# Performance work log

Hardware: AMD Instinct MI355X
Metric: run time of the kernel (lower is better)

Reference implementation:

```python
"""Hybrid decoder trunk: DEPTH post-norm (DeepNorm) layers, each a single gated-parallel mixer sub-layer.

Inputs:
  x              (BATCH, SEQ, D_MODEL)           residual stream
  w_in           (DEPTH, D_MODEL, IN_WIDTH)      single combined input projection
  b_in           (DEPTH, IN_WIDTH)
  attn_sinks     (DEPTH, N_Q_HEADS)              learned per-head sink logits
  gmlp_ln_g/b    (DEPTH, GMLP_WIDTH)             LayerNorm on the gMLP v-half
  w_spatial      (DEPTH, GMLP_GROUPS, CHUNK, CHUNK) per-group position mixing (causally masked)
  b_spatial      (DEPTH, GMLP_GROUPS, CHUNK)     per-position spatial bias
  w_branch_attn  (DEPTH, ATTN_WIDTH, D_MODEL)    attention branch -> D_MODEL
  w_branch_gmlp  (DEPTH, GMLP_WIDTH, D_MODEL)    gMLP branch -> D_MODEL
  w_out, b_out   (DEPTH, D_MODEL, D_MODEL), (DEPTH, D_MODEL)  single output projection
  ln_g, ln_b     (DEPTH, D_MODEL)                post-norm LayerNorm
Output: (BATCH, SEQ, D_MODEL)
"""
import jax, jax.numpy as jnp
from jax import lax
import numpy as np

D_MODEL = 1024
BATCH = 16
SEQ = 2048
DEPTH = 4

N_Q_HEADS = 8
N_KV_HEADS = 2
HEAD_DIM = 64
ATTN_WIDTH = N_Q_HEADS * HEAD_DIM
KV_WIDTH = N_KV_HEADS * HEAD_DIM
WINDOW = 128
ATTN_BLOCK = 128
GMLP_GROUPS = 4
GMLP_GROUP_DIM = 128
GMLP_WIDTH = GMLP_GROUPS * GMLP_GROUP_DIM
CHUNK = 128
SPLITS = (ATTN_WIDTH, KV_WIDTH, KV_WIDTH, ATTN_WIDTH,
          GMLP_WIDTH, GMLP_WIDTH, GMLP_WIDTH, D_MODEL, D_MODEL)
IN_WIDTH = sum(SPLITS)
ALPHA = (2 * DEPTH) ** 0.25
BETA = (8 * DEPTH) ** -0.25
LN_EPS = 1e-5


def layer_norm(x, g, b):
    xf = x.astype(jnp.float32)
    mu = xf.mean(-1, keepdims=True)
    var = jnp.square(xf - mu).mean(-1, keepdims=True)
    y = (xf - mu) * lax.rsqrt(var + LN_EPS)
    return (y * g.astype(jnp.float32) + b.astype(jnp.float32)).astype(x.dtype)


def alibi_slopes():
    h = jnp.arange(N_Q_HEADS, dtype=jnp.float32)
    return jnp.exp2(-8.0 * (h + 1.0) / N_Q_HEADS)


def split_columns(h):
    offs = [int(o) for o in np.cumsum(SPLITS)[:-1]]
    return jnp.split(h, offs, axis=-1)


def sliding_window_attention(q, k, v, sinks):
    """q: (B,S,Hq,Dh); k,v: (B,S,Hkv,Dh); sinks: (Hq,). Causal window WINDOW, banded blocks."""
    B, S = q.shape[0], q.shape[1]
    nb = S // ATTN_BLOCK
    grp = N_Q_HEADS // N_KV_HEADS
    qb = q.reshape(B, nb, ATTN_BLOCK, N_KV_HEADS, grp, HEAD_DIM)

    def band(t):
        tb = t.reshape(B, nb, ATTN_BLOCK, N_KV_HEADS, HEAD_DIM)
        prev = jnp.pad(tb, ((0, 0), (1, 0), (0, 0), (0, 0), (0, 0)))[:, :-1]
        return jnp.concatenate([prev, tb], axis=2)

    kb, vb = band(k), band(v)
    scores = jnp.einsum('bnqhgd,bnkhd->bnhgqk', qb, kb).astype(jnp.float32) * (HEAD_DIM ** -0.5)
    qi = jnp.arange(ATTN_BLOCK)[:, None]
    kj = jnp.arange(2 * ATTN_BLOCK)[None, :]
    dist = qi + ATTN_BLOCK - kj
    blk = jnp.arange(nb)[:, None, None]
    key_pos = blk * ATTN_BLOCK + qi - dist
    valid = (dist >= 0) & (dist < WINDOW) & (key_pos >= 0)
    slopes = alibi_slopes().reshape(N_KV_HEADS, grp)
    scores = scores - slopes[:, :, None, None] * dist.astype(jnp.float32)
    scores = jnp.where(valid[None, :, None, None], scores, -jnp.inf)
    sink = sinks.astype(jnp.float32).reshape(N_KV_HEADS, grp)[None, None, :, :, None, None]
    m = jnp.maximum(scores.max(-1, keepdims=True), sink)
    p = jnp.exp(scores - m)
    denom = p.sum(-1, keepdims=True) + jnp.exp(sink - m)
    out = jnp.einsum('bnhgqk,bnkhd->bnqhgd', (p / denom).astype(v.dtype), vb)
    return out.reshape(B, S, ATTN_WIDTH)


def chunked_spatial_gating(u, v, ln_g, ln_b, w_s, b_s):
    """u, v: (B,S,GMLP_WIDTH); w_s: (G,CHUNK,CHUNK); b_s: (G,CHUNK). Returns u * (W_s LN(v) + b)."""
    B, S = v.shape[0], v.shape[1]
    nc = S // CHUNK
    vn = layer_norm(v, ln_g, ln_b).reshape(B, nc, CHUNK, GMLP_GROUPS, GMLP_GROUP_DIM)
    causal = jnp.tril(jnp.ones((CHUNK, CHUNK), dtype=bool))
    w = jnp.where(causal[None], w_s, jnp.zeros_like(w_s))
    mixed = jnp.einsum('gts,bcsgd->bctgd', w, vn) + b_s.T[None, None, :, :, None]
    return u * mixed.reshape(B, S, GMLP_WIDTH)


def setup_inputs(seed: int = 0) -> dict:
    key = jax.random.key(seed)
    ks = jax.random.split(key, 16)
    f32 = jnp.float32
    x = jax.random.normal(ks[0], (BATCH, SEQ, D_MODEL), f32)
    w_in = jax.random.normal(ks[1], (DEPTH, D_MODEL, IN_WIDTH), f32) * D_MODEL ** -0.5
    b_in = jax.random.normal(ks[2], (DEPTH, IN_WIDTH), f32) * 0.02
    attn_sinks = jax.random.normal(ks[3], (DEPTH, N_Q_HEADS), f32) * 0.5
    gmlp_ln_g = 1.0 + 0.02 * jax.random.normal(ks[4], (DEPTH, GMLP_WIDTH), f32)
    gmlp_ln_b = 0.02 * jax.random.normal(ks[5], (DEPTH, GMLP_WIDTH), f32)
    w_spatial = jax.random.normal(ks[6], (DEPTH, GMLP_GROUPS, CHUNK, CHUNK), f32) * (0.5 * CHUNK ** -0.5)
    b_spatial = 1.0 + 0.02 * jax.random.normal(ks[7], (DEPTH, GMLP_GROUPS, CHUNK), f32)
    w_branch_attn = jax.random.normal(ks[8], (DEPTH, ATTN_WIDTH, D_MODEL), f32) * (ATTN_WIDTH ** -0.5 * BETA)
    w_branch_gmlp = jax.random.normal(ks[9], (DEPTH, GMLP_WIDTH, D_MODEL), f32) * (GMLP_WIDTH ** -0.5 * BETA)
    w_out = jax.random.normal(ks[10], (DEPTH, D_MODEL, D_MODEL), f32) * (D_MODEL ** -0.5 * BETA)
    b_out = 0.02 * jax.random.normal(ks[11], (DEPTH, D_MODEL), f32)
    ln_g = 1.0 + 0.02 * jax.random.normal(ks[12], (DEPTH, D_MODEL), f32)
    ln_b = 0.02 * jax.random.normal(ks[13], (DEPTH, D_MODEL), f32)
    return {"x": x, "w_in": w_in, "b_in": b_in, "attn_sinks": attn_sinks,
            "gmlp_ln_g": gmlp_ln_g, "gmlp_ln_b": gmlp_ln_b,
            "w_spatial": w_spatial, "b_spatial": b_spatial,
            "w_branch_attn": w_branch_attn, "w_branch_gmlp": w_branch_gmlp,
            "w_out": w_out, "b_out": b_out, "ln_g": ln_g, "ln_b": ln_b}


def reference(x, w_in, b_in, attn_sinks, gmlp_ln_g, gmlp_ln_b, w_spatial, b_spatial,
              w_branch_attn, w_branch_gmlp, w_out, b_out, ln_g, ln_b):
    B, S = x.shape[0], x.shape[1]
    for l in range(DEPTH):
        h = jnp.einsum('bsd,de->bse', x, w_in[l]) + b_in[l]
        q, k, v, z_a, u_g, v_g, z_g, g_a, g_g = split_columns(h)
        y_a = sliding_window_attention(q.reshape(B, S, N_Q_HEADS, HEAD_DIM),
                                       k.reshape(B, S, N_KV_HEADS, HEAD_DIM),
                                       v.reshape(B, S, N_KV_HEADS, HEAD_DIM),
                                       attn_sinks[l]) * jax.nn.silu(z_a)
        y_g = chunked_spatial_gating(jax.nn.gelu(u_g, approximate=False),
                                     jax.nn.gelu(v_g, approximate=False),
                                     gmlp_ln_g[l], gmlp_ln_b[l],
                                     w_spatial[l], b_spatial[l]) * jax.nn.silu(z_g)
        br_a = jnp.einsum('bse,ed->bsd', y_a, w_branch_attn[l])
        br_g = jnp.einsum('bse,ed->bsd', y_g, w_branch_gmlp[l])
        merged = jax.nn.sigmoid(g_a) * br_a + jax.nn.sigmoid(g_g) * br_g
        out = jnp.einsum('bsd,de->bse', merged, w_out[l]) + b_out[l]
        x = layer_norm(ALPHA * x + out, ln_g[l], ln_b[l])
    return x
```

## Files before the change

### kernel.hip

```cpp
#include <hip/hip_runtime.h>
#include <hip/hip_cooperative_groups.h>
#include <cstdio>
#include <cstdint>
namespace cg = cooperative_groups;

#define LAS __attribute__((address_space(3)))
typedef unsigned short bf16_t;
typedef short bf16x8 __attribute__((ext_vector_type(8)));
typedef short s16x4 __attribute__((ext_vector_type(4)));
typedef float f32x4 __attribute__((ext_vector_type(4)));
typedef float f32x2 __attribute__((ext_vector_type(2)));
typedef unsigned u32x4 __attribute__((ext_vector_type(4)));
typedef unsigned u32x2 __attribute__((ext_vector_type(2)));

constexpr int MROWS = 32768, DM = 1024, NIN = 4864, DEPTH = 4;
constexpr int C_Q = 0, C_K = 512, C_V = 640, C_ZA = 768, C_U = 1280, C_VG = 1792, C_ZG = 2304, C_GA = 2816, C_GG = 3840;
constexpr float ALPHA = 1.6817928305074290f;
constexpr float LN_EPS = 1e-5f;
constexpr size_t MiB = 1u << 20;
constexpr size_t WS_WIN = 0, WS_WBR = 38 * MiB, WS_WOUT = 46 * MiB, WS_WSP = 54 * MiB, WS_CTL = 55 * MiB, WS_XB = 56 * MiB, WS_Y = 120 * MiB, WS_H = 184 * MiB, WS_END = 488 * MiB;
constexpr int LDS_BYTES = 147456;

typedef __bf16 bf16x2_t __attribute__((ext_vector_type(2)));
__device__ __forceinline__ unsigned cvt_pk_bf16(float lo, float hi) { const f32x2 v = (f32x2){lo, hi}; const bf16x2_t r = __builtin_convertvector(v, bf16x2_t); return __builtin_bit_cast(unsigned, r); }
// ... 108 lines not shown
#pragma unroll
        for (int bj = 0; bj < 2; ++bj)
#pragma unroll
            for (int n = 0; n < 2; ++n) bv[bj][n] = *(const f32x4*)(bias + col0 + bj * HALF + n * 16);
#pragma unroll
        for (int ai = 0; ai < 2; ++ai)
#pragma unroll
            for (int m = 0; m < 4; ++m) { const size_t off = (size_t)(row0 + ai * HALF + m * 16) * DM + col0;
#pragma unroll
                for (int bj = 0; bj < 2; ++bj)
#pragma unroll
                    for (int n = 0; n < 2; ++n) { const f32x4 xv = *(const f32x4*)(xin + off + bj * HALF + n * 16);
                        *(f32x4*)(R + off + bj * HALF + n * 16) = xv * ALPHA + acc[ai][bj][m][n] + bv[bj][n]; }
                asm volatile("" ::: "memory"); }
    }
};

template <class Epi>
__device__ __forceinline__ void gemm_phase(LAS unsigned char* lds, const Gemm g, const Order& S, const Epi& E) {
    int tid_ = threadIdx.x; asm volatile("" : "+v"(tid_));
    const int tid = tid_, wid = __builtin_amdgcn_readfirstlane(tid >> 6), lane = tid & 63, wr = wid >> 2, wc = wid & 3, fr = lane & 15, fq = lane >> 4;
    const int K = g.K, nt = K / BK;
    unsigned voffA[2], voffB[2];
#pragma unroll
    for (int i = 0; i < 2; ++i) { int R, C; stage_rc(tid * 16 + i * 8192, R, C); const int Rb = Epi::PERM ? ((R & ~31) + perm32(R & 31)) : R;
        voffA[i] = (unsigned)(R * g.lda + C) * 2u; voffB[i] = (unsigned)(Rb * g.ldb + C) * 2u; }
    const size_t kstep = (size_t)(BK * 2);
    const size_t hstepA = (size_t)HALF * g.lda * 2, hstepB = (size_t)HALF * g.ldb * 2;
    const size_t tstepA = 2 * hstepA, tstepB = 2 * hstepB, khstep = (size_t)K * 2;
    const unsigned ldsw = (unsigned)wid * 1024u;
    const int aoff = lds_byte(wr * 64 + fr, fq * 8), boff = lds_byte(wc * 32 + fr, fq * 8);
#define PG8_SA(b, h) (((b) * 2 + (h)) * HTB)
#define PG8_SB(b, h) ((4 + (b) * 2 + (h)) * HTB)
#define PG8_STAGE(bufoff, gbase, voff) do { _Pragma("unroll") for (int _i = 0; _i < 2; ++_i) \
        __builtin_amdgcn_global_load_lds((const unsigned*)((const char*)(gbase) + (voff)[_i]), (LAS unsigned*)(lds + (bufoff) + ldsw + _i * 8192), 16, 0, 0); } while (0)
#define PG8_LDA(dst, b, h) do { _Pragma("unroll") for (int m = 0; m < 4; ++m) _Pragma("unroll") for (int k = 0; k < 2; ++k) dst[m][k] = *(const LAS bf16x8*)(lds + PG8_SA(b, h) + aoff + m * 2048 + k * 1024); } while (0)
#define PG8_LDB(dst, b, h) do { _Pragma("unroll") for (int n = 0; n < 2; ++n) _Pragma("unroll") for (int k = 0; k < 2; ++k) dst[n][k] = *(const LAS bf16x8*)(lds + PG8_SB(b, h) + boff + n * 2048 + k * 1024); } while (0)
#define PG8_MMA(ai, bj, At, Bt) do { __builtin_amdgcn_s_setprio(1); _Pragma("unroll") for (int m = 0; m < 4; ++m) _Pragma("unroll") for (int n = 0; n < 2; ++n) _Pragma("unroll") for (int k = 0; k < 2; ++k) \
        acc[ai][bj][m][n] = __builtin_amdgcn_mfma_f32_16x16x32_bf16(Bt[n][k], At[m][k], acc[ai][bj][m][n], 0, 0, 0); __builtin_amdgcn_s_setprio(0); } while (0)
#define PG8_WAIT_V(n) asm volatile("s_waitcnt vmcnt(" #n ")" ::: "memory")
#define PG8_WAIT_L(n) asm volatile("s_waitcnt lgkmcnt(" #n ")" ::: "memory")
#define PG8_BAR __builtin_amdgcn_s_barrier()
#define PG8_SCHED __builtin_amdgcn_sched_barrier(0)
    Unit cur, nxt; int ui = 0;
    if (!S.next(0, cur)) return;
    Acc acc;
#pragma unroll
    for (int a = 0; a < 2; ++a)
#pragma unroll
        for (int b = 0; b < 2; ++b)
#pragma unroll
            for (int m = 0; m < 4; ++m)
#pragma unroll
                for (int n = 0; n < 2; ++n) acc[a][b][m][n] = (f32x4){0.f, 0.f, 0.f, 0.f};
    bf16x8 At[4][2], B0[2][2], B1[2][2];
    const char* cA = (const char*)g.A + (size_t)cur.pm * tstepA + (size_t)cur.kh * khstep; const char* cB = (const char*)g.Bt + (size_t)cur.pn * tstepB + (size_t)cur.kh * khstep;
    PG8_STAGE(PG8_SB(0, 0), cB, voffB); PG8_STAGE(PG8_SB(0, 1), cB + hstepB, voffB); PG8_STAGE(PG8_SA(0, 0), cA, voffA); PG8_STAGE(PG8_SA(0, 1), cA + hstepA, voffA);
    if (wr == 1) PG8_BAR;
    PG8_WAIT_V(2); PG8_BAR;
    PG8_STAGE(PG8_SB(1, 0), cB + kstep, voffB); PG8_STAGE(PG8_SA(1, 0), cA + kstep, voffA); PG8_STAGE(PG8_SB(1, 1), cB + hstepB + kstep, voffB);
    PG8_WAIT_V(6); PG8_BAR;
    for (;;) {
        const bool has_next = S.next(ui + 1, nxt);
        const char* nA = has_next ? (const char*)g.A + (size_t)nxt.pm * tstepA + (size_t)nxt.kh * khstep : cA;
        const char* nB = has_next ? (const char*)g.Bt + (size_t)nxt.pn * tstepB + (size_t)nxt.kh * khstep : cB;
        for (int t = 0; t < nt; t += 2) {
            const bool last = (t == nt - 2);
            const char* a1 = cA + (size_t)(t + 1) * kstep;
            const char* a2 = last ? nA : cA + (size_t)(t + 2) * kstep; const char* b2 = last ? nB : cB + (size_t)(t + 2) * kstep;
            const char* a3 = a2 + kstep; const char* b3 = b2 + kstep;
            PG8_LDB(B0, 0, 0); PG8_LDB(B1, 0, 1); PG8_SCHED; PG8_LDA(At, 0, 0); PG8_STAGE(PG8_SA(1, 1), a1 + hstepA, voffA);
            PG8_WAIT_V(8); PG8_WAIT_L(0); PG8_BAR; PG8_MMA(0, 0, At, B0); PG8_MMA(0, 1, At, B1); PG8_BAR; PG8_SCHED;
            PG8_LDA(At, 0, 1); PG8_STAGE(PG8_SB(0, 0), b2, voffB); PG8_STAGE(PG8_SB(0, 1), b2 + hstepB, voffB); PG8_STAGE(PG8_SA(0, 0), a2, voffA);
            PG8_WAIT_V(8); PG8_WAIT_L(0); PG8_BAR; PG8_MMA(1, 0, At, B0); PG8_MMA(1, 1, At, B1); PG8_BAR; PG8_SCHED;
            PG8_LDB(B0, 1, 0); PG8_LDB(B1, 1, 1); PG8_SCHED; PG8_LDA(At, 1, 0); PG8_STAGE(PG8_SA(0, 1), a2 + hstepA, voffA);
            PG8_WAIT_V(8); PG8_WAIT_L(0); PG8_BAR; PG8_MMA(0, 0, At, B0); PG8_MMA(0, 1, At, B1); PG8_BAR; PG8_SCHED;
            PG8_LDA(At, 1, 1); PG8_STAGE(PG8_SB(1, 0), b3, voffB); PG8_STAGE(PG8_SB(1, 1), b3 + hstepB, voffB); PG8_STAGE(PG8_SA(1, 0), a3, voffA);
            PG8_WAIT_V(8); PG8_WAIT_L(0); PG8_BAR; PG8_MMA(1, 0, At, B0); PG8_MMA(1, 1, At, B1); PG8_BAR; PG8_SCHED;
        }
        if (wr == 0) PG8_BAR;
        E(acc, cur, wr, wc, fr, fq);
        if (!has_next) break;
        if (!E.keep(cur)) {
#pragma unroll
            for (int a = 0; a < 2; ++a)
#pragma unroll
                for (int b = 0; b < 2; ++b)
#pragma unroll
                    for (int m = 0; m < 4; ++m)
#pragma unroll
                        for (int n = 0; n < 2; ++n) acc[a][b][m][n] = (f32x4){0.f, 0.f, 0.f, 0.f};
        }
        cur = nxt; cA = nA; cB = nB; ++ui;
        if (wr == 1) PG8_BAR;
    }
    PG8_WAIT_V(0);
    PG8_BAR;
#undef PG8_SA
#undef PG8_SB
#undef PG8_STAGE
#undef PG8_LDA
#undef PG8_LDB
#undef PG8_MMA
#undef PG8_WAIT_V
#undef PG8_WAIT_L
#undef PG8_BAR
#undef PG8_SCHED
}
}

#define MFMA16(a, b, c) __builtin_amdgcn_mfma_f32_16x16x32_bf16((a), (b), (c), 0, 0, 0)

__device__ __forceinline__ unsigned f2bf(float f) { unsigned u = __float_as_uint(f); return (u + 0x7fffu + ((u >> 16) & 1u)) >> 16; }
__device__ __forceinline__ unsigned pk2(float lo, float hi) { return f2bf(lo) | (f2bf(hi) << 16); }
__device__ __forceinline__ void transpose_item(const float* W, int N, bf16_t* WT, int ldo, int col_off, LAS float* scr, int item, int lane) {
    const int nblk = N / 32, kb = item / nblk, nb = item % nblk, k0 = 64 * kb, n0 = 32 * nb;
#pragma unroll 8
    for (int i = 0; i < 32; ++i) { const int kk = 2 * i + (lane >> 5); scr[kk * 33 + (lane & 31)] = W[(size_t)(k0 + kk) * N + n0 + (lane & 31)]; }
    asm volatile("s_waitcnt lgkmcnt(0)" ::: "memory");
    const int c = lane & 7;
#pragma unroll
    for (int j = 0; j < 4; ++j) { const int n = (lane >> 3) + 8 * j; const LAS float* s = scr + (8 * c) * 33 + n;
        u32x4 o; o.x = pk2(s[0 * 33], s[1 * 33]); o.y = pk2(s[2 * 33], s[3 * 33]); o.z = pk2(s[4 * 33], s[5 * 33]); o.w = pk2(s[6 * 33], s[7 * 33]);
        *(u32x4*)(WT + (size_t)(n0 + n) * ldo + col_off + k0 + 8 * c) = o; }
    asm volatile("s_waitcnt lgkmcnt(0)" ::: "memory");
}

struct Params { const float* in[14]; float* out; unsigned char* ws; };

__device__ __forceinline__ void prologue_phase(const Params& p, LAS unsigned char* lds, int G, int vcu) {
    const int tid = threadIdx.x, wid = tid >> 6, lane = tid & 63;
    LAS float* scr = (LAS float*)(lds + wid * 16384);
    const int gw = vcu * 8 + wid, NGW = G * 8;
    bf16_t* WIN = (bf16_t*)(p.ws + WS_WIN); bf16_t* WBR = (bf16_t*)(p.ws + WS_WBR); bf16_t* WOUT = (bf16_t*)(p.ws + WS_WOUT);
    constexpr int I_IN = 16 * 152, I_BR = 8 * 32, I_OUT = 16 * 32, I_L = I_IN + 2 * I_BR + I_OUT;
    for (int it = gw; it < DEPTH * I_L; it += NGW) {
        const int l = it / I_L; int r = it % I_L;
        if (r < I_IN) { transpose_item(p.in[1] + (size_t)l * DM * NIN, NIN, WIN + (size_t)l * NIN * DM, DM, 0, scr, r, lane); continue; } r -= I_IN;
        if (r < I_BR) { transpose_item(p.in[8] + (size_t)l * 512 * DM, DM, WBR + (size_t)l * DM * DM, DM, 0, scr, r, lane); continue; } r -= I_BR;
        if (r < I_BR) { transpose_item(p.in[9] + (size_t)l * 512 * DM, DM, WBR + (size_t)l * DM * DM, DM, 512, scr, r, lane); continue; } r -= I_BR;
        transpose_item(p.in[10] + (size_t)l * DM * DM, DM, WOUT + (size_t)l * DM * DM, DM, 0, scr, r, lane);
    }
    const size_t gt = (size_t)vcu * 512 + tid, NGT = (size_t)G * 512;
    const f32x4* x4 = (const f32x4*)p.in[0]; u32x4* xb = (u32x4*)(p.ws + WS_XB);
    for (size_t i = gt; i < (size_t)MROWS * DM / 8; i += NGT) { const f32x4 a = x4[2 * i], b = x4[2 * i + 1];
        u32x4 o; o.x = pk2(a[0], a[1]); o.y = pk2(a[2], a[3]); o.z = pk2(b[0], b[1]); o.w = pk2(b[2], b[3]); xb[i] = o; }
    bf16_t* WSP = (bf16_t*)(p.ws + WS_WSP);
    for (size_t i = gt; i < (size_t)DEPTH * 4 * 128 * 128; i += NGT) { const int s = (int)(i & 127), t = (int)((i >> 7) & 127); WSP[i] = (bf16_t)(s <= t ? f2bf(p.in[6][i]) : 0u); }
}

constexpr int KL_PITCH = 144, KL_HEAD = 256 * KL_PITCH, VT_OFF = 2 * KL_HEAD, VT_PITCH = 528, VT_HEAD = 64 * VT_PITCH, VN_PITCH = 1032;
static_assert(VT_OFF + 2 * VT_HEAD <= LDS_BYTES && 128 * VN_PITCH <= LDS_BYTES, "LDS map");

__device__ __forceinline__ void mixer_phase(LAS unsigned char* lds, const bf16_t* H, bf16_t* Y, const bf16_t* Wsp, const float* sinks, const float* lng, const float* lnb, const float* bsp, int G, int vcu) {
    int tid_ = threadIdx.x; asm volatile("" : "+v"(tid_));
    const int tid = tid_, wid = __builtin_amdgcn_readfirstlane(tid >> 6), lane = tid & 63, fr = lane & 15, fq = lane >> 4;
    for (int item = vcu; item < MROWS / 128; item += G) {
        const int blk = item & 15; const size_t row0 = (size_t)item * 128;
#pragma unroll
        for (int j = 0; j < 8; ++j) { const int idx = tid + 512 * j, chunk = idx & 7, key = (idx >> 3) & 255, hk = idx >> 11;
            u32x4 v = (u32x4){0u, 0u, 0u, 0u};
            if (blk > 0 || key >= 128) v = *(const u32x4*)(H + (row0 + key - 128) * NIN + C_K + hk * 64 + chunk * 8);
            *(LAS u32x4*)(lds + hk * KL_HEAD + key * KL_PITCH + chunk * 16) = v; }
#pragma unroll
        for (int j = 0; j < 4; ++j) { const int idx = tid + 512 * j, kp = idx & 127, dc = (idx >> 7) & 7, hk = idx >> 10;
            u32x4 v0 = (u32x4){0u, 0u, 0u, 0u}, v1 = v0;
            if (blk > 0 || kp >= 64) { const bf16_t* src = H + (row0 + 2 * kp - 128) * NIN + C_V + hk * 64 + dc * 8; v0 = *(const u32x4*)src; v1 = *(const u32x4*)(src + NIN); }
            LAS unsigned char* dst = lds + VT_OFF + hk * VT_HEAD + (dc * 8) * VT_PITCH + kp * 4;
            *(LAS unsigned*)(dst + 0 * VT_PITCH) = (v0.x & 0xffffu) | (v1.x << 16); *(LAS unsigned*)(dst + 1 * VT_PITCH) = (v0.x >> 16) | (v1.x & 0xffff0000u);
            *(LAS unsigned*)(dst + 2 * VT_PITCH) = (v0.y & 0xffffu) | (v1.y << 16); *(LAS unsigned*)(dst + 3 * VT_PITCH) = (v0.y >> 16) | (v1.y & 0xffff0000u);
            *(LAS unsigned*)(dst + 4 * VT_PITCH) = (v0.z & 0xffffu) | (v1.z << 16); *(LAS unsigned*)(dst + 5 * VT_PITCH) = (v0.z >> 16) | (v1.z & 0xffff0000u);
            *(LAS unsigned*)(dst + 6 * VT_PITCH) = (v0.w & 0xffffu) | (v1.w << 16); *(LAS unsigned*)(dst + 7 * VT_PITCH) = (v0.w >> 16) | (v1.w & 0xffff0000u); }
        __syncthreads();
        {
            const int a = wid, st = a < 6 ? a : 6, qi = 16 * a + fr;
            const bf16_t* hrow = H + (row0 + qi) * NIN;
#pragma unroll 1
            for (int h = 0; h < 8; ++h) {
                const int hk = h >> 2;
                bf16x8 Qf[2]; Qf[0] = *(const bf16x8*)(hrow + C_Q + h * 64 + fq * 8); Qf[1] = *(const bf16x8*)(hrow + C_Q + h * 64 + 32 + fq * 8);
                f32x4 sc[10];
                const LAS unsigned char* kb = lds + hk * KL_HEAD + (16 * st + fr) * KL_PITCH + fq * 16;
#pragma unroll
                for (int t = 0; t < 10; ++t) { sc[t] = (f32x4){0.f, 0.f, 0.f, 0.f};
#pragma unroll
                    for (int ks = 0; ks < 2; ++ks) { const bf16x8 Kf = *(const LAS bf16x8*)(kb + t * 16 * KL_PITCH + ks * 64); sc[t] = MFMA16(Kf, Qf[ks], sc[t]); }
                    if ((t & 3) == 3) asm volatile("" ::: "memory"); }
                const float slope = exp2f(-(float)(h + 1)), sink = sinks[h];
                int dbase = qi + 128 - 16 * st - 4 * fq; asm volatile("" : "+v"(dbase));
                float mx = -INFINITY;
#pragma unroll
                for (int t = 0; t < 10; ++t)
#pragma unroll
                    for (int i = 0; i < 4; ++i) { const int dist = dbase - (16 * t + i), kj = qi + 128 - dist;
                        const bool valid = dist >= 0 && dist < 128 && (blk > 0 || kj >= 128);
                        const float v = valid ? sc[t][i] * 0.125f - slope * (float)dist : -INFINITY; sc[t][i] = v; mx = fmaxf(mx, v); }
                mx = fmaxf(mx, shx(mx, 16, lane)); mx = fmaxf(mx, shx(mx, 32, lane)); mx = fmaxf(mx, sink);
                float sum = 0.f;
#pragma unroll
                for (int t = 0; t < 10; ++t)
#pragma unroll
                    for (int i = 0; i < 4; ++i) { const float pv = __expf(sc[t][i] - mx); sc[t][i] = pv; sum += pv; }
                sum += shx(sum, 16, lane); sum += shx(sum, 32, lane);
                const float inv = 1.0f / (sum + __expf(sink - mx));
                f32x4 o[4];
#pragma unroll
                for (int dt = 0; dt < 4; ++dt) o[dt] = (f32x4){0.f, 0.f, 0.f, 0.f};
                const LAS unsigned char* vb = lds + VT_OFF + hk * VT_HEAD + fr * VT_PITCH + (16 * st + 4 * fq) * 2;
#pragma unroll
                for (int u = 0; u < 5; ++u) {
                    u32x4 pw; pw.x = cvt_pk_bf16(sc[2 * u][0], sc[2 * u][1]); pw.y = cvt_pk_bf16(sc[2 * u][2], sc[2 * u][3]);
                    pw.z = cvt_pk_bf16(sc[2 * u + 1][0], sc[2 * u + 1][1]); pw.w = cvt_pk_bf16(sc[2 * u + 1][2], sc[2 * u + 1][3]);
                    const bf16x8 Pf = __builtin_bit_cast(bf16x8, pw);
#pragma unroll
                    for (int dt = 0; dt < 4; ++dt) { const LAS unsigned char* ad = vb + dt * 16 * VT_PITCH + u * 64;
                        const s16x4 lo = *(const LAS s16x4*)ad, hi = *(const LAS s16x4*)(ad + 32);
                        const bf16x8 Vf = __builtin_shufflevector(lo, hi, 0, 1, 2, 3, 4, 5, 6, 7);
                        o[dt] = MFMA16(Vf, Pf, o[dt]); }
                    asm volatile("" ::: "memory"); }
#pragma unroll
                for (int dt = 0; dt < 4; ++dt) { const int col = h * 64 + 16 * dt + 4 * fq;
                    const u32x2 z = *(const u32x2*)(hrow + C_ZA + col);
                    u32x2 w; w.x = cvt_pk_bf16(o[dt][0] * inv * bf_lo(z.x), o[dt][1] * inv * bf_hi(z.x)); w.y = cvt_pk_bf16(o[dt][2] * inv * bf_lo(z.y), o[dt][3] * inv * bf_hi(z.y));
                    *(u32x2*)(Y + (row0 + qi) * DM + col) = w; }
            }
        }
        __syncthreads();
        {
            float gg[8], bb[8];
#pragma unroll
            for (int e = 0; e < 8; ++e) { gg[e] = lng[8 * lane + e]; bb[e] = lnb[8 * lane + e]; }
#pragma unroll 2
            for (int rr = 0; rr < 16; ++rr) { const int s = 16 * wid + rr;
                const u32x4 w = *(const u32x4*)(H + (row0 + s) * NIN + C_VG + 8 * lane);
                float x[8] = {bf_lo(w.x), bf_hi(w.x), bf_lo(w.y), bf_hi(w.y), bf_lo(w.z), bf_hi(w.z), bf_lo(w.w), bf_hi(w.w)};
                float sm = 0.f;
#pragma unroll
                for (int e = 0; e < 8; ++e) sm += x[e];
                const float mean = wave_sum(sm, lane) * (1.0f / 512.0f); float sq = 0.f;
#pragma unroll
                for (int e = 0; e < 8; ++e) { x[e] -= mean; sq += x[e] * x[e]; }
                const float rstd = rsqrtf(wave_sum(sq, lane) * (1.0f / 512.0f) + LN_EPS);
#pragma unroll
                for (int e = 0; e < 8; ++e) x[e] = x[e] * rstd * gg[e] + bb[e];
                u32x2 o0, o1; o0.x = cvt_pk_bf16(x[0], x[1]); o0.y = cvt_pk_bf16(x[2], x[3]); o1.x = cvt_pk_bf16(x[4], x[5]); o1.y = cvt_pk_bf16(x[6], x[7]);
                LAS unsigned char* dst = lds + s * VN_PITCH + lane * 16;
                *(LAS u32x2*)dst = o0; *(LAS u32x2*)(dst + 8) = o1; }
        }
        __syncthreads();
        {
            const int g = wid >> 1, dh = wid & 1, cbase = g * 128 + 64 * dh;
            const bf16_t* wg = Wsp + (size_t)g * 128 * 128;
#pragma unroll 1
            for (int dt = 0; dt < 4; ++dt) {
                bf16x8 Vn[4];
#pragma unroll
                for (int ks = 0; ks < 4; ++ks) { const LAS bf16_t* src = (const LAS bf16_t*)(lds + (32 * ks + 8 * fq) * VN_PITCH) + cbase + 16 * dt + fr;
#pragma unroll
                    for (int j = 0; j < 8; ++j) Vn[ks][j] = (short)src[j * (VN_PITCH / 2)]; }
                const int cc = cbase + 16 * dt + 4 * fq;
#pragma unroll 1
                for (int tt = 0; tt < 8; ++tt) {
                    f32x4 acc = (f32x4){0.f, 0.f, 0.f, 0.f};
                    const bf16_t* wrow = wg + (16 * tt + fr) * 128 + 8 * fq;
#pragma unroll
                    for (int ks = 0; ks < 4; ++ks) if (ks <= tt / 2) { const bf16x8 Wf = *(const bf16x8*)(wrow + 32 * ks); acc = MFMA16(Vn[ks], Wf, acc); }
                    const int t = 16 * tt + fr; const float bs = bsp[g * 128 + t];
                    const bf16_t* hrow = H + (row0 + t) * NIN;
                    const u32x2 uu = *(const u32x2*)(hrow + C_U + cc), zz = *(const u32x2*)(hrow + C_ZG + cc);
                    u32x2 w; w.x = cvt_pk_bf16(bf_lo(uu.x) * (acc[0] + bs) * bf_lo(zz.x), bf_hi(uu.x) * (acc[1] + bs) * bf_hi(zz.x));
                    w.y = cvt_pk_bf16(bf_lo(uu.y) * (acc[2] + bs) * bf_lo(zz.y), bf_hi(uu.y) * (acc[3] + bs) * bf_hi(zz.y));
                    *(u32x2*)(Y + (row0 + t) * DM + 512 + cc) = w;
                }
            }
        }
        __syncthreads();
    }
}

__device__ __forceinline__ void ln_phase(float* R, bf16_t* XB, const float* g, const float* b, int G, int vcu, bool write_bf) {
    int tid_ = threadIdx.x; asm volatile("" : "+v"(tid_));
    const int tid = tid_, wid = tid >> 6, lane = tid & 63;
    f32x4 gv[4], bv[4];
#pragma unroll
    for (int j = 0; j < 4; ++j) { gv[j] = ((const f32x4*)g)[lane + 64 * j]; bv[j] = ((const f32x4*)b)[lane + 64 * j]; }
    for (int m = vcu * 8 + wid; m < MROWS; m += G * 8) {
        f32x4* xr = (f32x4*)(R + (size_t)m * DM) + lane;
        f32x4 v[4]; float s = 0.f;
#pragma unroll
        for (int j = 0; j < 4; ++j) { v[j] = xr[64 * j]; s += (v[j][0] + v[j][1]) + (v[j][2] + v[j][3]); }
        const float mean = wave_sum(s, lane) * (1.f / DM); float s2 = 0.f;
#pragma unroll
        for (int j = 0; j < 4; ++j) { v[j] = v[j] - mean; s2 += (v[j][0] * v[j][0] + v[j][1] * v[j][1]) + (v[j][2] * v[j][2] + v[j][3] * v[j][3]); }
        const float rstd = rsqrtf(wave_sum(s2, lane) * (1.f / DM) + LN_EPS);
        u32x2* o8 = (u32x2*)(XB + (size_t)m * DM) + lane;
#pragma unroll
        for (int j = 0; j < 4; ++j) { const f32x4 y = v[j] * rstd * gv[j] + bv[j]; xr[64 * j] = y;
            if (write_bf) { u32x2 w; w.x = cvt_pk_bf16(y[0], y[1]); w.y = cvt_pk_bf16(y[2], y[3]); o8[64 * j] = w; } }
    }
}

#define XB_TMO      128
#define XB_XCNT(j)  (256  + 64 * (j))
#define XB_XSUB(j)  (1280 + 64 * (j))
#define XB_XGEN(j)  (2304 + 64 * (j))
#define XB_TOP      3328
#define XB_TOPGEN   3392
#define XCD_BAR_WORDS 3456
#define XB_SPIN_CAP (1u << 18)
__device__ __forceinline__ unsigned xb_ld(unsigned* p)              { return __hip_atomic_load(p, __ATOMIC_RELAXED, __HIP_MEMORY_SCOPE_AGENT); }
__device__ __forceinline__ unsigned xb_add(unsigned* p, unsigned v) { return __hip_atomic_fetch_add(p, v, __ATOMIC_RELAXED, __HIP_MEMORY_SCOPE_AGENT); }
__device__ __forceinline__ unsigned xb_xcc_id() { return (unsigned)__builtin_amdgcn_s_getreg((3 << 11) | 20) & 0xFu; }
#define XB_SPIN(cond, bar) do { unsigned _sp = 0; while (cond) { __builtin_amdgcn_s_sleep(1); \
    if ((++_sp & 255u) == 0u) { if (xb_ld(&(bar)[XB_TMO])) break; if (_sp > XB_SPIN_CAP) { atomicAdd(&(bar)[XB_TMO], 1u); break; } } } } while (0)
struct XcdBarrier { unsigned* bar; unsigned x; volatile LAS unsigned* st; };
__device__ __forceinline__ XcdBarrier xcd_barrier_post(unsigned* bar, volatile LAS unsigned* st) {
    XcdBarrier b; b.bar = bar; b.x = xb_xcc_id(); b.st = st;
    if (threadIdx.x == 0) (void)xb_add(&bar[XB_XCNT(b.x)], 1u);
    return b;
}
__device__ __forceinline__ void xcd_barrier_complete(unsigned* bar, unsigned x, unsigned& nloc, unsigned& nx) {
    const unsigned G = gridDim.x * gridDim.y * gridDim.z;
    unsigned sum, cnt, mine, sp = 0u;
    for (;;) {
        sum = 0u; cnt = 0u; mine = 0u;
#pragma unroll
        for (unsigned j = 0; j < 16; ++j) { const unsigned c = xb_ld(&bar[XB_XCNT(j)]); sum += c; cnt += (c > 0u) ? 1u : 0u; mine = (j == x) ? c : mine; }
        if (sum == G) break;
        __builtin_amdgcn_s_sleep(1);
        if ((++sp & 255u) == 0u) { if (xb_ld(&bar[XB_TMO])) break; if (sp > XB_SPIN_CAP) { atomicAdd(&bar[XB_TMO], 1u); break; } }
    }
    nloc = mine > 0u ? mine : 1u; nx = cnt > 0u ? cnt : 1u;
}
__device__ __forceinline__ void xcd_barrier(const XcdBarrier& b) {
    asm volatile("s_waitcnt vmcnt(0)" ::: "memory");
    __syncthreads();
    if (threadIdx.x == 0) {
        unsigned* bar = b.bar;
        __builtin_amdgcn_s_waitcnt(0);
        unsigned nloc = b.st[0], nx = b.st[1];
        if (nloc == 0u) { xcd_barrier_complete(bar, b.x, nloc, nx); b.st[0] = nloc; b.st[1] = nx; }
        const unsigned old = xb_add(&bar[XB_XSUB(b.x)], 1u);
        const unsigned gen = old / nloc;
        if (old + 1u == (gen + 1u) * nloc) {
            __builtin_amdgcn_fence(__ATOMIC_RELEASE, "agent");
            asm volatile("s_waitcnt vmcnt(0)" ::: "memory");
            const unsigned og = xb_add(&bar[XB_TOP], 1u);
            const unsigned tg = og / nx;
            if (og + 1u == (tg + 1u) * nx) xb_add(&bar[XB_TOPGEN], 1u);
            else XB_SPIN(xb_ld(&bar[XB_TOPGEN]) == tg, bar);
            __builtin_amdgcn_fence(__ATOMIC_ACQUIRE, "agent");
            xb_add(&bar[XB_XGEN(b.x)], 1u);
            asm volatile("s_waitcnt vmcnt(0)" ::: "memory");
        } else {
            XB_SPIN(xb_ld(&bar[XB_XGEN(b.x)]) == gen, bar);
            __builtin_amdgcn_fence(__ATOMIC_ACQUIRE, "agent");
            asm volatile("s_waitcnt vmcnt(0)" ::: "memory");
        }
    }
    __syncthreads();
}
#define grid_barrier(g) xcd_barrier(xbar)

__global__ void __launch_bounds__(512, 2) fwd_megakernel(Params p) {
    extern __shared__ __attribute__((aligned(16))) unsigned char lds_raw[];
    LAS unsigned char* lds = (LAS unsigned char*)lds_raw;
    cg::grid_group grid = cg::this_grid();
    const int G = gridDim.x, bx = blockIdx.x;
    const int vcu = (G % 8 == 0) ? (bx % 8) * (G / 8) + bx / 8 : bx;

    volatile LAS unsigned* xst = (volatile LAS unsigned*)(lds + LDS_BYTES - 64);
    if (threadIdx.x < 2) xst[threadIdx.x] = 0u;
    __syncthreads();
    XcdBarrier xbar = xcd_barrier_post((unsigned*)(p.ws + WS_CTL), xst);
    grid.sync();
    prologue_phase(p, lds, G, vcu);
    grid_barrier(grid);
#pragma unroll 1
    for (int l = 0; l < DEPTH; ++l) {
        unsigned char* ws = p.ws; asm volatile("" : "+s"(ws));
        bf16_t* WIN = (bf16_t*)(ws + WS_WIN); bf16_t* WBR = (bf16_t*)(ws + WS_WBR); bf16_t* WOUT = (bf16_t*)(ws + WS_WOUT); bf16_t* WSP = (bf16_t*)(ws + WS_WSP);
        bf16_t* XB = (bf16_t*)(ws + WS_XB); bf16_t* Y = (bf16_t*)(ws + WS_Y); bf16_t* H = (bf16_t*)(ws + WS_H);
        {
            pg8::Gemm g{XB, WIN + (size_t)l * NIN * DM, DM, DM, DM}; pg8::Order S; S.init(MROWS, NIN, G, bx, 1);
            pg8::EpiH E{H, p.in[2] + (size_t)l * NIN};
            pg8::gemm_phase<pg8::EpiH>(lds, g, S, E);
        }
        grid_barrier(grid);
        mixer_phase(lds, H, Y, WSP + (size_t)l * 4 * 128 * 128, p.in[3] + l * 8, p.in[4] + l * 512, p.in[5] + l * 512, p.in[7] + l * 512, G, vcu);
        grid_barrier(grid);
        {
            pg8::Gemm g{Y, WBR + (size_t)l * DM * DM, 512, DM, DM}; pg8::Order S; S.init(MROWS, DM, G, bx, 2);
            pg8::EpiMerge E{H};
            pg8::gemm_phase<pg8::EpiMerge>(lds, g, S, E);
        }
        grid_barrier(grid);
        {
            pg8::Gemm g{H, WOUT + (size_t)l * DM * DM, DM, NIN, DM}; pg8::Order S; S.init(MROWS, DM, G, bx, 1);
            pg8::EpiRes E{l == 0 ? p.in[0] : (const float*)p.out, p.out, p.in[11] + (size_t)l * DM};
            pg8::gemm_phase<pg8::EpiRes>(lds, g, S, E);
        }
        grid_barrier(grid);
        ln_phase(p.out, XB, p.in[12] + (size_t)l * DM, p.in[13] + (size_t)l * DM, G, vcu, l + 1 < DEPTH);
        if (l + 1 < DEPTH) grid_barrier(grid);
    }
}

extern "C" void kernel_launch(void* const* d_in, const int* in_sizes, int n_in, void* d_out, int out_size, void* d_ws, size_t ws_size, hipStream_t stream) {
    static int grid_blocks = 0;
    if (grid_blocks == 0) {
        if (n_in != 14 || out_size != MROWS * DM || ws_size < WS_END) { fprintf(stderr, "kernel_launch: unexpected shapes (n_in %d out %d ws %zu)\n", n_in, out_size, ws_size); grid_blocks = -1; return; }
        int dev = 0, cus = 0, per_cu = 0;
        hipGetDevice(&dev);
        hipDeviceGetAttribute(&cus, hipDeviceAttributeMultiprocessorCount, dev);
        hipFuncSetAttribute((const void*)fwd_megakernel, hipFuncAttributeMaxDynamicSharedMemorySize, LDS_BYTES);
        hipOccupancyMaxActiveBlocksPerMultiprocessor(&per_cu, (const void*)fwd_megakernel, 512, LDS_BYTES);
        if (per_cu < 1) { fprintf(stderr, "kernel_launch: occupancy query says %d blocks/CU\n", per_cu); per_cu = 1; }
        grid_blocks = cus * per_cu;
    }
    if (grid_blocks < 0) return;
    if (hipMemsetAsync((char*)d_ws + WS_CTL, 0, 16384, stream) != hipSuccess) { fprintf(stderr, "kernel_launch: memset failed\n"); return; }
    Params p{};
    for (int i = 0; i < 14; ++i) p.in[i] = (const float*)d_in[i];
    p.out = (float*)d_out; p.ws = (unsigned char*)d_ws;
    void* args[] = {&p};
// ... 4 lines not shown
```

Baseline: 3.095 ms.

## Prefetch mixer operands into registers and widen epilogue stores via permuted output columns

The mixer phase now issues all K/V global loads into registers before any LDS writes, and loads the first head's Q/Z and the gMLP v-half rows before the barrier so global latency overlaps the sync. Inside the head and spatial loops, the next iteration's Q, Z, W, U, Z_g and bias are software-prefetched into registers. A permuted row mapping (prow) for the V and Vn fragment reads lets each lane own 8 contiguous output columns, so epilogues use 16-byte stores in place of 8-byte ones. The spatial gating also drops the causal ks<=tt/2 skip and always runs all four MFMAs. The register buffering raises VGPR pressure and can lower occupancy.

```diff
diff --git a/kernel.hip b/kernel.hip
--- a/kernel.hip
+++ b/kernel.hip
@@ -284,39 +284,56 @@
 constexpr int KL_PITCH = 144, KL_HEAD = 256 * KL_PITCH, VT_OFF = 2 * KL_HEAD, VT_PITCH = 528, VT_HEAD = 64 * VT_PITCH, VN_PITCH = 1032;
 static_assert(VT_OFF + 2 * VT_HEAD <= LDS_BYTES && 128 * VN_PITCH <= LDS_BYTES, "LDS map");
 
+__device__ __forceinline__ f32x4 bf4_lo(u32x4 w) { return (f32x4){bf_lo(w.x), bf_hi(w.x), bf_lo(w.y), bf_hi(w.y)}; }
+__device__ __forceinline__ f32x4 bf4_hi(u32x4 w) { return (f32x4){bf_lo(w.z), bf_hi(w.z), bf_lo(w.w), bf_hi(w.w)}; }
+__device__ __forceinline__ u32x4 pack8(f32x4 a, f32x4 b) { u32x4 w; w.x = cvt_pk_bf16(a[0], a[1]); w.y = cvt_pk_bf16(a[2], a[3]); w.z = cvt_pk_bf16(b[0], b[1]); w.w = cvt_pk_bf16(b[2], b[3]); return w; }
+
 __device__ __forceinline__ void mixer_phase(LAS unsigned char* lds, const bf16_t* H, bf16_t* Y, const bf16_t* Wsp, const float* sinks, const float* lng, const float* lnb, const float* bsp, int G, int vcu) {
     int tid_ = threadIdx.x; asm volatile("" : "+v"(tid_));
     const int tid = tid_, wid = __builtin_amdgcn_readfirstlane(tid >> 6), lane = tid & 63, fr = lane & 15, fq = lane >> 4;
+    const int prow = 8 * (fr >> 2) + (fr & 3);
     for (int item = vcu; item < MROWS / 128; item += G) {
         const int blk = item & 15; const size_t row0 = (size_t)item * 128;
-#pragma unroll
-        for (int j = 0; j < 8; ++j) { const int idx = tid + 512 * j, chunk = idx & 7, key = (idx >> 3) & 255, hk = idx >> 11;
-            u32x4 v = (u32x4){0u, 0u, 0u, 0u};
-            if (blk > 0 || key >= 128) v = *(const u32x4*)(H + (row0 + key - 128) * NIN + C_K + hk * 64 + chunk * 8);
-            *(LAS u32x4*)(lds + hk * KL_HEAD + key * KL_PITCH + chunk * 16) = v; }
-#pragma unroll
-        for (int j = 0; j < 4; ++j) { const int idx = tid + 512 * j, kp = idx & 127, dc = (idx >> 7) & 7, hk = idx >> 10;
-            u32x4 v0 = (u32x4){0u, 0u, 0u, 0u}, v1 = v0;
-            if (blk > 0 || kp >= 64) { const bf16_t* src = H + (row0 + 2 * kp - 128) * NIN + C_V + hk * 64 + dc * 8; v0 = *(const u32x4*)src; v1 = *(const u32x4*)(src + NIN); }
-            LAS unsigned char* dst = lds + VT_OFF + hk * VT_HEAD + (dc * 8) * VT_PITCH + kp * 4;
-            *(LAS unsigned*)(dst + 0 * VT_PITCH) = (v0.x & 0xffffu) | (v1.x << 16); *(LAS unsigned*)(dst + 1 * VT_PITCH) = (v0.x >> 16) | (v1.x & 0xffff0000u);
-            *(LAS unsigned*)(dst + 2 * VT_PITCH) = (v0.y & 0xffffu) | (v1.y << 16); *(LAS unsigned*)(dst + 3 * VT_PITCH) = (v0.y >> 16) | (v1.y & 0xffff0000u);
-            *(LAS unsigned*)(dst + 4 * VT_PITCH) = (v0.z & 0xffffu) | (v1.z << 16); *(LAS unsigned*)(dst + 5 * VT_PITCH) = (v0.z >> 16) | (v1.z & 0xffff0000u);
-            *(LAS unsigned*)(dst + 6 * VT_PITCH) = (v0.w & 0xffffu) | (v1.w << 16); *(LAS unsigned*)(dst + 7 * VT_PITCH) = (v0.w >> 16) | (v1.w & 0xffff0000u); }
-        __syncthreads();
+        {
+            u32x4 kv[8], va[4], vb2[4];
+#pragma unroll
+            for (int j = 0; j < 8; ++j) { const int idx = tid + 512 * j, chunk = idx & 7, key = (idx >> 3) & 255, hk = idx >> 11;
+                kv[j] = (u32x4){0u, 0u, 0u, 0u};
+                if (blk > 0 || key >= 128) kv[j] = *(const u32x4*)(H + (row0 + key - 128) * NIN + C_K + hk * 64 + chunk * 8); }
+#pragma unroll
+            for (int j = 0; j < 4; ++j) { const int idx = tid + 512 * j, kp = idx & 127, dc = (idx >> 7) & 7, hk = idx >> 10;
+                va[j] = (u32x4){0u, 0u, 0u, 0u}; vb2[j] = va[j];
+                if (blk > 0 || kp >= 64) { const bf16_t* src = H + (row0 + 2 * kp - 128) * NIN + C_V + hk * 64 + dc * 8; va[j] = *(const u32x4*)src; vb2[j] = *(const u32x4*)(src + NIN); } }
+#pragma unroll
+            for (int j = 0; j < 8; ++j) { const int idx = tid + 512 * j, chunk = idx & 7, key = (idx >> 3) & 255, hk = idx >> 11;
+                *(LAS u32x4*)(lds + hk * KL_HEAD + key * KL_PITCH + chunk * 16) = kv[j]; }
+#pragma unroll
+            for (int j = 0; j < 4; ++j) { const int idx = tid + 512 * j, kp = idx & 127, dc = (idx >> 7) & 7, hk = idx >> 10;
+                const u32x4 v0 = va[j], v1 = vb2[j];
+                LAS unsigned char* dst = lds + VT_OFF + hk * VT_HEAD + (dc * 8) * VT_PITCH + kp * 4;
+                *(LAS unsigned*)(dst + 0 * VT_PITCH) = (v0.x & 0xffffu) | (v1.x << 16); *(LAS unsigned*)(dst + 1 * VT_PITCH) = (v0.x >> 16) | (v1.x & 0xffff0000u);
+                *(LAS unsigned*)(dst + 2 * VT_PITCH) = (v0.y & 0xffffu) | (v1.y << 16); *(LAS unsigned*)(dst + 3 * VT_PITCH) = (v0.y >> 16) | (v1.y & 0xffff0000u);
+                *(LAS unsigned*)(dst + 4 * VT_PITCH) = (v0.z & 0xffffu) | (v1.z << 16); *(LAS unsigned*)(dst + 5 * VT_PITCH) = (v0.z >> 16) | (v1.z & 0xffff0000u);
+                *(LAS unsigned*)(dst + 6 * VT_PITCH) = (v0.w & 0xffffu) | (v1.w << 16); *(LAS unsigned*)(dst + 7 * VT_PITCH) = (v0.w >> 16) | (v1.w & 0xffff0000u); }
+        }
         {
             const int a = wid, st = a < 6 ? a : 6, qi = 16 * a + fr;
             const bf16_t* hrow = H + (row0 + qi) * NIN;
+            bf16x8 Qn0 = *(const bf16x8*)(hrow + C_Q + fq * 8), Qn1 = *(const bf16x8*)(hrow + C_Q + 32 + fq * 8);
+            u32x4 Zn0 = *(const u32x4*)(hrow + C_ZA + 8 * fq), Zn1 = *(const u32x4*)(hrow + C_ZA + 32 + 8 * fq);
+            __syncthreads();
 #pragma unroll 1
             for (int h = 0; h < 8; ++h) {
-                const int hk = h >> 2;
-                bf16x8 Qf[2]; Qf[0] = *(const bf16x8*)(hrow + C_Q + h * 64 + fq * 8); Qf[1] = *(const bf16x8*)(hrow + C_Q + h * 64 + 32 + fq * 8);
+                const int hk = h >> 2, hn = h < 7 ? h + 1 : 7;
+                const bf16x8 Q0 = Qn0, Q1 = Qn1; const u32x4 Z0 = Zn0, Z1 = Zn1;
+                Qn0 = *(const bf16x8*)(hrow + C_Q + hn * 64 + fq * 8); Qn1 = *(const bf16x8*)(hrow + C_Q + hn * 64 + 32 + fq * 8);
+                Zn0 = *(const u32x4*)(hrow + C_ZA + hn * 64 + 8 * fq); Zn1 = *(const u32x4*)(hrow + C_ZA + hn * 64 + 32 + 8 * fq);
                 f32x4 sc[10];
                 const LAS unsigned char* kb = lds + hk * KL_HEAD + (16 * st + fr) * KL_PITCH + fq * 16;
 #pragma unroll
                 for (int t = 0; t < 10; ++t) { sc[t] = (f32x4){0.f, 0.f, 0.f, 0.f};
-#pragma unroll
-                    for (int ks = 0; ks < 2; ++ks) { const bf16x8 Kf = *(const LAS bf16x8*)(kb + t * 16 * KL_PITCH + ks * 64); sc[t] = MFMA16(Kf, Qf[ks], sc[t]); }
+                    const bf16x8 Kf0 = *(const LAS bf16x8*)(kb + t * 16 * KL_PITCH), Kf1 = *(const LAS bf16x8*)(kb + t * 16 * KL_PITCH + 64);
+                    sc[t] = MFMA16(Kf0, Q0, sc[t]); sc[t] = MFMA16(Kf1, Q1, sc[t]);
                     if ((t & 3) == 3) asm volatile("" ::: "memory"); }
                 const float slope = exp2f(-(float)(h + 1)), sink = sinks[h];
                 int dbase = qi + 128 - 16 * st - 4 * fq; asm volatile("" : "+v"(dbase));
@@ -338,33 +355,31 @@
                 f32x4 o[4];
 #pragma unroll
                 for (int dt = 0; dt < 4; ++dt) o[dt] = (f32x4){0.f, 0.f, 0.f, 0.f};
-                const LAS unsigned char* vb = lds + VT_OFF + hk * VT_HEAD + fr * VT_PITCH + (16 * st + 4 * fq) * 2;
+                const LAS unsigned char* vb = lds + VT_OFF + hk * VT_HEAD + prow * VT_PITCH + (16 * st + 4 * fq) * 2;
 #pragma unroll
                 for (int u = 0; u < 5; ++u) {
-                    u32x4 pw; pw.x = cvt_pk_bf16(sc[2 * u][0], sc[2 * u][1]); pw.y = cvt_pk_bf16(sc[2 * u][2], sc[2 * u][3]);
-                    pw.z = cvt_pk_bf16(sc[2 * u + 1][0], sc[2 * u + 1][1]); pw.w = cvt_pk_bf16(sc[2 * u + 1][2], sc[2 * u + 1][3]);
-                    const bf16x8 Pf = __builtin_bit_cast(bf16x8, pw);
-#pragma unroll
-                    for (int dt = 0; dt < 4; ++dt) { const LAS unsigned char* ad = vb + dt * 16 * VT_PITCH + u * 64;
+                    const bf16x8 Pf = __builtin_bit_cast(bf16x8, pack8(sc[2 * u], sc[2 * u + 1]));
+#pragma unroll
+                    for (int dt = 0; dt < 4; ++dt) { const LAS unsigned char* ad = vb + (32 * (dt >> 1) + 4 * (dt & 1)) * VT_PITCH + u * 64;
                         const s16x4 lo = *(const LAS s16x4*)ad, hi = *(const LAS s16x4*)(ad + 32);
                         const bf16x8 Vf = __builtin_shufflevector(lo, hi, 0, 1, 2, 3, 4, 5, 6, 7);
                         o[dt] = MFMA16(Vf, Pf, o[dt]); }
                     asm volatile("" ::: "memory"); }
-#pragma unroll
-                for (int dt = 0; dt < 4; ++dt) { const int col = h * 64 + 16 * dt + 4 * fq;
-                    const u32x2 z = *(const u32x2*)(hrow + C_ZA + col);
-                    u32x2 w; w.x = cvt_pk_bf16(o[dt][0] * inv * bf_lo(z.x), o[dt][1] * inv * bf_hi(z.x)); w.y = cvt_pk_bf16(o[dt][2] * inv * bf_lo(z.y), o[dt][3] * inv * bf_hi(z.y));
-                    *(u32x2*)(Y + (row0 + qi) * DM + col) = w; }
+                bf16_t* yrow = Y + (row0 + qi) * DM + h * 64 + 8 * fq;
+                *(u32x4*)yrow = pack8(o[0] * inv * bf4_lo(Z0), o[1] * inv * bf4_hi(Z0));
+                *(u32x4*)(yrow + 32) = pack8(o[2] * inv * bf4_lo(Z1), o[3] * inv * bf4_hi(Z1));
             }
         }
-        __syncthreads();
-        {
+        {
+            u32x4 vr[16];
+#pragma unroll
+            for (int rr = 0; rr < 16; ++rr) vr[rr] = *(const u32x4*)(H + (row0 + 16 * wid + rr) * NIN + C_VG + 8 * lane);
             float gg[8], bb[8];
 #pragma unroll
             for (int e = 0; e < 8; ++e) { gg[e] = lng[8 * lane + e]; bb[e] = lnb[8 * lane + e]; }
-#pragma unroll 2
-            for (int rr = 0; rr < 16; ++rr) { const int s = 16 * wid + rr;
-                const u32x4 w = *(const u32x4*)(H + (row0 + s) * NIN + C_VG + 8 * lane);
+            __syncthreads();
+#pragma unroll
+            for (int rr = 0; rr < 16; ++rr) { const int s = 16 * wid + rr; const u32x4 w = vr[rr];
                 float x[8] = {bf_lo(w.x), bf_hi(w.x), bf_lo(w.y), bf_hi(w.y), bf_lo(w.z), bf_hi(w.z), bf_lo(w.w), bf_hi(w.w)};
                 float sm = 0.f;
 #pragma unroll
@@ -381,28 +396,38 @@
         }
         __syncthreads();
         {
-            const int g = wid >> 1, dh = wid & 1, cbase = g * 128 + 64 * dh;
-            const bf16_t* wg = Wsp + (size_t)g * 128 * 128;
+            const int g = wid >> 1, dh = wid & 1;
+            const bf16_t* wg = Wsp + (size_t)g * 128 * 128 + fr * 128 + 8 * fq;
+            const float* bsg = bsp + g * 128 + fr;
 #pragma unroll 1
-            for (int dt = 0; dt < 4; ++dt) {
-                bf16x8 Vn[4];
-#pragma unroll
-                for (int ks = 0; ks < 4; ++ks) { const LAS bf16_t* src = (const LAS bf16_t*)(lds + (32 * ks + 8 * fq) * VN_PITCH) + cbase + 16 * dt + fr;
-#pragma unroll
-                    for (int j = 0; j < 8; ++j) Vn[ks][j] = (short)src[j * (VN_PITCH / 2)]; }
-                const int cc = cbase + 16 * dt + 4 * fq;
+            for (int p = 0; p < 2; ++p) {
+                const int cbase = g * 128 + 64 * dh + 32 * p;
+                bf16x8 Vn[4][2];
+#pragma unroll
+                for (int ks = 0; ks < 4; ++ks)
+#pragma unroll
+                    for (int d2 = 0; d2 < 2; ++d2) { const LAS bf16_t* src = (const LAS bf16_t*)(lds + (32 * ks + 8 * fq) * VN_PITCH) + cbase + 4 * d2 + prow;
+#pragma unroll
+                        for (int j = 0; j < 8; ++j) Vn[ks][d2][j] = (short)src[j * (VN_PITCH / 2)]; }
+                const bf16_t* hbase = H + (row0 + fr) * NIN + cbase + 8 * fq;
+                bf16_t* ybase = Y + (row0 + fr) * DM + 512 + cbase + 8 * fq;
+                bf16x8 Wn[4]; u32x4 Un, Zn; float bsn;
+#pragma unroll
+                for (int ks = 0; ks < 4; ++ks) Wn[ks] = *(const bf16x8*)(wg + 32 * ks);
+                Un = *(const u32x4*)(hbase + C_U); Zn = *(const u32x4*)(hbase + C_ZG); bsn = bsg[0];
 #pragma unroll 1
                 for (int tt = 0; tt < 8; ++tt) {
-                    f32x4 acc = (f32x4){0.f, 0.f, 0.f, 0.f};
-                    const bf16_t* wrow = wg + (16 * tt + fr) * 128 + 8 * fq;
-#pragma unroll
-                    for (int ks = 0; ks < 4; ++ks) if (ks <= tt / 2) { const bf16x8 Wf = *(const bf16x8*)(wrow + 32 * ks); acc = MFMA16(Vn[ks], Wf, acc); }
-                    const int t = 16 * tt + fr; const float bs = bsp[g * 128 + t];
-                    const bf16_t* hrow = H + (row0 + t) * NIN;
-                    const u32x2 uu = *(const u32x2*)(hrow + C_U + cc), zz = *(const u32x2*)(hrow + C_ZG + cc);
-                    u32x2 w; w.x = cvt_pk_bf16(bf_lo(uu.x) * (acc[0] + bs) * bf_lo(zz.x), bf_hi(uu.x) * (acc[1] + bs) * bf_hi(zz.x));
-                    w.y = cvt_pk_bf16(bf_lo(uu.y) * (acc[2] + bs) * bf_lo(zz.y), bf_hi(uu.y) * (acc[3] + bs) * bf_hi(zz.y));
-                    *(u32x2*)(Y + (row0 + t) * DM + 512 + cc) = w;
+                    bf16x8 Wc[4];
+#pragma unroll
+                    for (int ks = 0; ks < 4; ++ks) Wc[ks] = Wn[ks];
+                    const u32x4 Uc = Un, Zc = Zn; const float bs = bsn; const int tn = tt < 7 ? tt + 1 : 7;
+#pragma unroll
+                    for (int ks = 0; ks < 4; ++ks) Wn[ks] = *(const bf16x8*)(wg + (size_t)tn * 16 * 128 + 32 * ks);
+                    Un = *(const u32x4*)(hbase + (size_t)tn * 16 * NIN + C_U); Zn = *(const u32x4*)(hbase + (size_t)tn * 16 * NIN + C_ZG); bsn = bsg[tn * 16];
+                    f32x4 acc0 = (f32x4){0.f, 0.f, 0.f, 0.f}, acc1 = acc0;
+#pragma unroll
+                    for (int ks = 0; ks < 4; ++ks) { acc0 = MFMA16(Vn[ks][0], Wc[ks], acc0); acc1 = MFMA16(Vn[ks][1], Wc[ks], acc1); }
+                    *(u32x4*)(ybase + (size_t)tt * 16 * DM) = pack8(bf4_lo(Uc) * (acc0 + bs) * bf4_lo(Zc), bf4_hi(Uc) * (acc1 + bs) * bf4_hi(Zc));
                 }
             }
         }
```

Result: faster. 2.909 ms (-6.0%).
